# Kernel optimization log

Hardware: AMD Instinct MI355X
Metric: run time of the kernel (lower is better)

The kernel has to match this reference:

```python
"""One inference step (1 layer) of a hybrid decoder: parallel short-gated-convolution and
sliding-window GQA-with-sinks mixers sharing one combined input projection, merged by
per-channel sigmoid gates and one output projection, followed by a SwiGLU FFN.

Inputs:
  x_prompt     (BATCH, SEQ, D_MODEL)           new sequences, positions 0..SEQ-1
  x_sample     (DEC_BATCH, DEC_SEQ, D_MODEL)   new tokens at positions PAST_LEN..PAST_LEN+DEC_SEQ-1
  cache_k_win  (DEPTH, DEC_BATCH, W_BUF, N_KV_HEADS, HEAD_DIM)  last W_BUF=min(WINDOW,PAST_LEN) keys (normed, rotated)
  cache_v_win  (DEPTH, DEC_BATCH, W_BUF, N_KV_HEADS, HEAD_DIM)  last W_BUF values
  state_conv   (DEPTH, DEC_BATCH, CONV_WIDTH-1, D_CONV)          last conv input rows u = C*h
  weights (leading DEPTH axis): norm_mix, w_in, q_norm, k_norm, sinks, conv_w, w_out,
                                norm_ffn, w_gate_up, w_down
Returns tuple:
  (y_prompt (BATCH, SEQ, D_MODEL),
   y_sample (DEC_BATCH, DEC_SEQ, D_MODEL),
   prompt_k_win (DEPTH, BATCH, WINDOW, N_KV_HEADS, HEAD_DIM),
   prompt_v_win (DEPTH, BATCH, WINDOW, N_KV_HEADS, HEAD_DIM),
   prompt_conv  (DEPTH, BATCH, CONV_WIDTH-1, D_CONV),
   sample_k_win (DEPTH, DEC_BATCH, W_BUF, N_KV_HEADS, HEAD_DIM),
   sample_v_win (DEPTH, DEC_BATCH, W_BUF, N_KV_HEADS, HEAD_DIM),
   sample_conv  (DEPTH, DEC_BATCH, CONV_WIDTH-1, D_CONV))
"""
import jax, jax.numpy as jnp
from jax import lax
import numpy as np

D_MODEL = 2048
BATCH = 1
SEQ = 8192
DEPTH = 1
DEC_BATCH = 128
DEC_SEQ = 4
PAST_LEN = 8192

N_HEADS = 32
HEAD_DIM = 64
N_KV_HEADS = 4
GROUP = N_HEADS // N_KV_HEADS
D_ATTN = N_HEADS * HEAD_DIM
D_KV = N_KV_HEADS * HEAD_DIM
WINDOW = 128
BLOCK = WINDOW
D_CONV = D_MODEL
CONV_WIDTH = 3
D_FF = -(-8 * D_MODEL // (3 * 256)) * 256
ROPE_THETA = 10000.0
EPS = 1e-6
NEG_INF = -1e30
SPLIT_SIZES = (D_ATTN, D_KV, D_KV, D_CONV, D_CONV, D_CONV, D_ATTN, D_CONV)
D_IN = sum(SPLIT_SIZES)


def _rms_norm(x, g):
    x32 = x.astype(jnp.float32)
    y = x32 * lax.rsqrt(jnp.mean(x32 * x32, axis=-1, keepdims=True) + EPS)
    return (y * g.astype(jnp.float32)).astype(x.dtype)


def _rope(x, pos):
    inv = ROPE_THETA ** (-jnp.arange(0, HEAD_DIM, 2, dtype=jnp.float32) / HEAD_DIM)
    ang = pos.astype(jnp.float32)[:, None] * inv[None, :]
    cos = jnp.cos(ang)[:, None, :]
    sin = jnp.sin(ang)[:, None, :]
    x32 = x.astype(jnp.float32)
    x1, x2 = x32[..., : HEAD_DIM // 2], x32[..., HEAD_DIM // 2:]
    return jnp.concatenate([x1 * cos - x2 * sin, x2 * cos + x1 * sin], axis=-1).astype(x.dtype)


def _project(x, norm_g, w_in, q_g, k_g, pos):
    xn = _rms_norm(x, norm_g)
    z = xn @ w_in
    idx = [int(i) for i in np.cumsum(SPLIT_SIZES)[:-1]]
    q, k, v, h, b, c, ga, gc = jnp.split(z, idx, axis=-1)
    lead = x.shape[:-1]
    q = q.reshape(*lead, N_HEADS, HEAD_DIM)
    k = k.reshape(*lead, N_KV_HEADS, HEAD_DIM)
    v = v.reshape(*lead, N_KV_HEADS, HEAD_DIM)
    q = _rope(_rms_norm(q, q_g), pos)
    k = _rope(_rms_norm(k, k_g), pos)
    u = c * h
    return q, k, v, u, b, ga, gc


def _sink_attention(q, k, v, q_pos, k_pos, sinks):
    s = jnp.einsum('...qkgd,...skd->...kgqs', q, k).astype(jnp.float32) * (HEAD_DIM ** -0.5)
    rel = q_pos[..., :, None] - k_pos[..., None, :]
    valid = (rel >= 0) & (rel < WINDOW) & (k_pos[..., None, :] >= 0)
    s = jnp.where(valid[..., None, None, :, :], s, NEG_INF)
    sink = sinks.astype(jnp.float32).reshape(N_KV_HEADS, GROUP)[:, :, None, None]
    m = jnp.maximum(jnp.max(s, axis=-1, keepdims=True), sink)
    p = jnp.exp(s - m)
    p = p / (jnp.sum(p, axis=-1, keepdims=True) + jnp.exp(sink - m))
    return jnp.einsum('...kgqs,...skd->...qkgd', p.astype(v.dtype), v)


def _causal_conv(u_ext, w):
    t = u_ext.shape[1] - (CONV_WIDTH - 1)
    out = w[0] * u_ext[:, 0:t]
    for j in range(1, CONV_WIDTH):
        out = out + w[j] * u_ext[:, j:j + t]
    return out


def _merge_out(attn, conv, b, ga, gc, w_out):
    mix = jax.nn.sigmoid(ga) * attn + jax.nn.sigmoid(gc) * (b * conv)
    return mix @ w_out


def _ffn(x, norm_g, w_gate_up, w_down):
    h = _rms_norm(x, norm_g) @ w_gate_up
    g, u = jnp.split(h, 2, axis=-1)
    return (jax.nn.silu(g) * u) @ w_down


def _prompt_layer(x, norm_mix, w_in, q_norm, k_norm, sinks, conv_w, w_out, norm_ffn, w_gate_up, w_down):
    bsz, t, _ = x.shape
    pos = jnp.arange(t, dtype=jnp.int32)
    q, k, v, u, b, ga, gc = _project(x, norm_mix, w_in, q_norm, k_norm, pos)
    nb = t // BLOCK
    qb = q.reshape(bsz, nb, BLOCK, N_KV_HEADS, GROUP, HEAD_DIM)

    def band(a):
        ab = a.reshape(bsz, nb, BLOCK, N_KV_HEADS, HEAD_DIM)
        prev = jnp.pad(ab[:, :-1], ((0, 0), (1, 0), (0, 0), (0, 0), (0, 0)))
        return jnp.concatenate([prev, ab], axis=2)

    q_pos = pos.reshape(nb, BLOCK)
    k_pos = jnp.concatenate([q_pos - BLOCK, q_pos], axis=1)
    attn = _sink_attention(qb, band(k), band(v), q_pos, k_pos, sinks).reshape(bsz, t, D_ATTN)
    u_ext = jnp.pad(u, ((0, 0), (CONV_WIDTH - 1, 0), (0, 0)))
    conv = _causal_conv(u_ext, conv_w)
    y = x + _merge_out(attn, conv, b, ga, gc, w_out)
    y = y + _ffn(y, norm_ffn, w_gate_up, w_down)
    w_buf = min(WINDOW, t)
    return y, k[:, t - w_buf:], v[:, t - w_buf:], u_ext[:, -(CONV_WIDTH - 1):]


def _sample_layer(x, k_buf, v_buf, conv_buf, norm_mix, w_in, q_norm, k_norm, sinks, conv_w, w_out, norm_ffn, w_gate_up, w_down):
    nseq, t, _ = x.shape
    w_buf = k_buf.shape[1]
    pos = PAST_LEN + jnp.arange(t, dtype=jnp.int32)
    q, k, v, u, b, ga, gc = _project(x, norm_mix, w_in, q_norm, k_norm, pos)
    k_all = jnp.concatenate([k_buf.astype(k.dtype), k], axis=1)
    v_all = jnp.concatenate([v_buf.astype(v.dtype), v], axis=1)
    k_pos = jnp.concatenate([PAST_LEN - w_buf + jnp.arange(w_buf, dtype=jnp.int32), pos])
    qg = q.reshape(nseq, t, N_KV_HEADS, GROUP, HEAD_DIM)
    attn = _sink_attention(qg, k_all, v_all, pos, k_pos, sinks).reshape(nseq, t, D_ATTN)
    u_ext = jnp.concatenate([conv_buf.astype(u.dtype), u], axis=1)
    conv = _causal_conv(u_ext, conv_w)
    y = x + _merge_out(attn, conv, b, ga, gc, w_out)
    y = y + _ffn(y, norm_ffn, w_gate_up, w_down)
    return y, k_all[:, -w_buf:], v_all[:, -w_buf:], u_ext[:, -(CONV_WIDTH - 1):]


def setup_inputs(seed: int = 0) -> dict:
    key = jax.random.key(seed)
    ks = jax.random.split(key, 16)
    f32 = jnp.float32
    w_buf = min(WINDOW, PAST_LEN)
    nrm = lambda k, shape: jax.random.normal(k, shape, dtype=f32)
    return {
        'x_prompt': nrm(ks[0], (BATCH, SEQ, D_MODEL)),
        'x_sample': nrm(ks[1], (DEC_BATCH, DEC_SEQ, D_MODEL)),
        'cache_k_win': nrm(ks[2], (DEPTH, DEC_BATCH, w_buf, N_KV_HEADS, HEAD_DIM)),
        'cache_v_win': nrm(ks[3], (DEPTH, DEC_BATCH, w_buf, N_KV_HEADS, HEAD_DIM)),
        'state_conv': nrm(ks[4], (DEPTH, DEC_BATCH, CONV_WIDTH - 1, D_CONV)),
        'norm_mix': 1.0 + 0.1 * nrm(ks[5], (DEPTH, D_MODEL)),
        'w_in': nrm(ks[6], (DEPTH, D_MODEL, D_IN)) * D_MODEL ** -0.5,
        'q_norm': 1.0 + 0.1 * nrm(ks[7], (DEPTH, HEAD_DIM)),
        'k_norm': 1.0 + 0.1 * nrm(ks[8], (DEPTH, HEAD_DIM)),
        'sinks': 0.5 * nrm(ks[9], (DEPTH, N_HEADS)),
        'conv_w': nrm(ks[10], (DEPTH, CONV_WIDTH, D_CONV)) * CONV_WIDTH ** -0.5,
        'w_out': nrm(ks[11], (DEPTH, D_ATTN, D_MODEL)) * D_ATTN ** -0.5,
        'norm_ffn': 1.0 + 0.1 * nrm(ks[12], (DEPTH, D_MODEL)),
        'w_gate_up': nrm(ks[13], (DEPTH, D_MODEL, 2 * D_FF)) * D_MODEL ** -0.5,
        'w_down': nrm(ks[14], (DEPTH, D_FF, D_MODEL)) * D_FF ** -0.5,
    }


def reference(x_prompt, x_sample, cache_k_win, cache_v_win, state_conv, norm_mix, w_in, q_norm, k_norm, sinks, conv_w, w_out, norm_ffn, w_gate_up, w_down):
    yp, ys = x_prompt, x_sample
    pk, pv, pc, sk, sv, sc = [], [], [], [], [], []
    for l in range(DEPTH):
        params = (norm_mix[l], w_in[l], q_norm[l], k_norm[l], sinks[l], conv_w[l],
                  w_out[l], norm_ffn[l], w_gate_up[l], w_down[l])
        yp, k_new, v_new, c_new = _prompt_layer(yp, *params)
        pk.append(k_new); pv.append(v_new); pc.append(c_new)
        ys, k_s, v_s, c_s = _sample_layer(ys, cache_k_win[l], cache_v_win[l], state_conv[l], *params)
        sk.append(k_s); sv.append(v_s); sc.append(c_s)
    return (yp, ys, jnp.stack(pk), jnp.stack(pv), jnp.stack(pc), jnp.stack(sk), jnp.stack(sv), jnp.stack(sc))
```

## Files before the change

kernel.hip:

```cpp
#include <hip/hip_runtime.h>
#include <hip/hip_cooperative_groups.h>
#include <cstdio>
namespace cg = cooperative_groups;
#define REP_P0 1
#define REP_P1 1
#define REP_P2 1
#define REP_P3 1
#define REP_P4 1
#define REP_SYNC 0

#define LAS __attribute__((address_space(3)))
#define DI __device__ __forceinline__
typedef unsigned short bf16_t;
typedef short bf16x8 __attribute__((ext_vector_type(8)));
typedef short s16x4 __attribute__((ext_vector_type(4)));
typedef float f32x4 __attribute__((ext_vector_type(4)));
typedef float f32x16 __attribute__((ext_vector_type(16)));
typedef unsigned u32x4 __attribute__((ext_vector_type(4)));
typedef unsigned u32x2 __attribute__((ext_vector_type(2)));

constexpr int DM = 2048, TP = 8192, TS = 512, MT = TP + TS, DIN = 12800, DFF = 5632, NGU = 2 * DFF;
constexpr float EPS = 1e-6f;
constexpr int NPOS = 8196;
constexpr size_t O_YP = 0, O_YS = (size_t)TP * DM, O_PK = O_YS + (size_t)TS * DM, O_PV = O_PK + 32768, O_PC = O_PV + 32768,
                 O_SK = O_PC + 4096, O_SV = O_SK + 4194304, O_SC = O_SV + 4194304;
constexpr size_t WS_WIN = 0, WS_WOUT = WS_WIN + (size_t)DIN * DM * 2, WS_WGU = WS_WOUT + (size_t)DM * DM * 2, WS_WDN = WS_WGU + (size_t)NGU * DM * 2,
                 WS_XN = WS_WDN + (size_t)DM * DFF * 2, WS_Q = WS_XN + (size_t)MT * DM * 2, WS_K = WS_Q + (size_t)MT * DM * 2, WS_V = WS_K + (size_t)MT * 256 * 2,
                 WS_U = WS_V + (size_t)MT * 256 * 2, WS_BG = WS_U + (size_t)MT * DM * 2, WS_SGA = WS_BG + (size_t)MT * DM * 2, WS_COS = WS_SGA + (size_t)MT * DM * 2,
                 WS_SIN = WS_COS + (size_t)NPOS * 32 * 4, WS_SSQ = WS_SIN + (size_t)NPOS * 32 * 4, WS_BAR = WS_SSQ + (size_t)MT * 32 * 4, WS_END = WS_BAR + 16384;
constexpr size_t WS_MIX = WS_XN, WS_A2 = WS_Q, WS_HID = WS_U;
static_assert((size_t)MT * DFF * 2 <= 3 * (size_t)MT * DM * 2, "hidden fits in U|BG|SGA");

struct Params {
    const float *xp, *xs, *ck, *cv, *sconv, *norm_mix, *w_in, *q_norm, *k_norm, *sinks, *conv_w, *w_out, *norm_ffn, *w_gu, *w_dn;
    float* out; unsigned char* ws; long never;
};

typedef float f32x2 __attribute__((ext_vector_type(2)));
typedef __bf16 bf16x2v __attribute__((ext_vector_type(2)));
DI unsigned pk2(float lo, float hi) { const f32x2 f = {lo, hi}; return __builtin_bit_cast(unsigned, __builtin_convertvector(f, bf16x2v)); }
DI u32x2 pk4(f32x4 v) { u32x2 r; r.x = pk2(v[0], v[1]); r.y = pk2(v[2], v[3]); return r; }
DI float bf_lo(unsigned w) { return __uint_as_float(w << 16); }
DI float bf_hi(unsigned w) { return __uint_as_float(w & 0xffff0000u); }
DI f32x4 unpk4(u32x2 w) { return (f32x4){bf_lo(w.x), bf_hi(w.x), bf_lo(w.y), bf_hi(w.y)}; }
DI float sigmoidf_(float x) { return __builtin_amdgcn_rcpf(1.0f + __builtin_amdgcn_exp2f(-1.44269504089f * x)); }
DI float wave_sum(float v) {
#pragma unroll
    for (int o = 1; o < 64; o <<= 1) v += __shfl_xor(v, o);
    return v;
}


#define XB_TMO      128
#define XB_XCNT(j)  (256  + 64 * (j))
#define XB_XSUB(j)  (1280 + 64 * (j))
#define XB_XGEN(j)  (2304 + 64 * (j))
#define XB_TOP      3328
#define XB_TOPGEN   3392
#define XCD_BAR_WORDS 3456
#define XB_SPIN_CAP (1u << 20)
DI unsigned xb_ld(unsigned* p)              { return __hip_atomic_load(p, __ATOMIC_RELAXED, __HIP_MEMORY_SCOPE_AGENT); }
DI unsigned xb_add(unsigned* p, unsigned v) { return __hip_atomic_fetch_add(p, v, __ATOMIC_RELAXED, __HIP_MEMORY_SCOPE_AGENT); }
DI unsigned xb_xcc_id() { return (unsigned)__builtin_amdgcn_s_getreg((3 << 11) | 20) & 0xFu; }
#define XB_SPIN(cond, bar) do { unsigned _sp = 0; while (cond) { __builtin_amdgcn_s_sleep(1); \
    if ((++_sp & 255u) == 0u) { if (xb_ld(&(bar)[XB_TMO])) break; if (_sp > XB_SPIN_CAP) { atomicAdd(&(bar)[XB_TMO], 1u); break; } } } } while (0)
struct XcdBarrier { unsigned* bar; unsigned x; volatile LAS unsigned* st; };
DI XcdBarrier xcd_barrier_post(unsigned* bar, volatile LAS unsigned* st) {
    XcdBarrier b; b.bar = bar; b.x = xb_xcc_id(); b.st = st;
    if (threadIdx.x == 0) (void)xb_add(&bar[XB_XCNT(b.x)], 1u);
    return b;
}
DI void xcd_barrier_complete(unsigned* bar, unsigned x, unsigned& nloc, unsigned& nx) {
    const unsigned G = gridDim.x * gridDim.y * gridDim.z;
    unsigned sum, cnt, mine, sp = 0u;
    for (;;) {
        sum = 0u; cnt = 0u; mine = 0u;
#pragma unroll
        for (unsigned j = 0; j < 16; ++j) { const unsigned c = xb_ld(&bar[XB_XCNT(j)]); sum += c; cnt += (c > 0u) ? 1u : 0u; mine = (j == x) ? c : mine; }
        if (sum == G) break;
        __builtin_amdgcn_s_sleep(1);
        if ((++sp & 255u) == 0u) { if (xb_ld(&bar[XB_TMO])) break; if (sp > XB_SPIN_CAP) { atomicAdd(&bar[XB_TMO], 1u); break; } }
    }
    nloc = mine > 0u ? mine : 1u; nx = cnt > 0u ? cnt : 1u;
}
DI void xcd_barrier(const XcdBarrier& b) {
    asm volatile("s_waitcnt vmcnt(0)" ::: "memory");
    __syncthreads();
    if (threadIdx.x == 0) {
        unsigned* bar = b.bar;
        __builtin_amdgcn_s_waitcnt(0);
        unsigned nloc = b.st[0], nx = b.st[1];
        if (nloc == 0u) { xcd_barrier_complete(bar, b.x, nloc, nx); b.st[0] = nloc; b.st[1] = nx; }
        const unsigned old = xb_add(&bar[XB_XSUB(b.x)], 1u);
        const unsigned gen = old / nloc;
        if (old + 1u == (gen + 1u) * nloc) {
            __builtin_amdgcn_fence(__ATOMIC_RELEASE, "agent");
            asm volatile("s_waitcnt vmcnt(0)" ::: "memory");
            const unsigned og = xb_add(&bar[XB_TOP], 1u);
            const unsigned tg = og / nx;
            if (og + 1u == (tg + 1u) * nx) xb_add(&bar[XB_TOPGEN], 1u);
            else XB_SPIN(xb_ld(&bar[XB_TOPGEN]) == tg, bar);
            __builtin_amdgcn_fence(__ATOMIC_ACQUIRE, "agent");
            xb_add(&bar[XB_XGEN(b.x)], 1u);
            asm volatile("s_waitcnt vmcnt(0)" ::: "memory");
        } else {
            XB_SPIN(xb_ld(&bar[XB_XGEN(b.x)]) == gen, bar);
            __builtin_amdgcn_fence(__ATOMIC_ACQUIRE, "agent");
            asm volatile("s_waitcnt vmcnt(0)" ::: "memory");
        }
    }
    __syncthreads();
}

namespace pg8 {
constexpr int BM = 256, BK = 64, HALF = 128, HTB = HALF * BK * 2, STAGE_BYTES = 8 * HTB, NXCD = 8, WGM = 8;
DI int lds_byte(int r, int c) { const int st = (r >> 4) * 2 + (c >> 5), rr = r & 15, cc = c & 31, ob = rr * 64 + cc * 2; return st * 1024 + (ob ^ (((ob >> 9) & 1) << 5)); }
DI void stage_rc(int b, int& R, int& C) { const int st = b / 1024, sb = b % 1024, swz = sb ^ (((sb >> 9) & 1) << 5); R = (st >> 1) * 16 + swz / 64; C = (st & 1) * 32 + (swz % 64) / 2; }
struct Unit { int pm, pn; };
struct Gemm { const bf16_t* A; const bf16_t* Bt; int M, N, K; };
struct StaticOrder {
    int nM, nN, nwg, G, c;
    DI void init(int M, int N, int G_, int c_) { nM = M / BM; nN = N / BM; nwg = nM * nN; G = G_; c = c_; }
    DI bool next(int i, Unit& u) const {
        const long L = (long)i * G + c; if (L >= nwg) return false;
        int wgid = (int)L; { const int q = nwg / NXCD, r = nwg % NXCD, xcd = wgid % NXCD, off = wgid / NXCD; wgid = (xcd < r ? xcd * (q + 1) : r * (q + 1) + (xcd - r) * q) + off; }
        const int nig = WGM * nN, gid = wgid / nig, fm = gid * WGM, gsz = (nM - fm) < WGM ? (nM - fm) : WGM;
        u.pm = fm + ((wgid % nig) % gsz); u.pn = (wgid % nig) / gsz; return true;
    }
};

template <class Epi>
DI void gemm_phase(LAS unsigned char* lds, const Gemm g, const StaticOrder& S, const Epi& E) {
    const int tid = threadIdx.x, wid = __builtin_amdgcn_readfirstlane(tid >> 6), lane = tid & 63, wr = wid >> 2, wc = wid & 3, fr = lane & 15, fq = lane >> 4;
    const int K = g.K, nt = K / BK;
    unsigned voffA[2];
#pragma unroll
    for (int i = 0; i < 2; ++i) { int R, C; stage_rc(tid * 16 + i * 8192, R, C); voffA[i] = (unsigned)(R * K + C) * 2u; }
    const size_t kstep = (size_t)(BK * 2);
    const size_t hstep = (size_t)HALF * K * 2;
    const size_t tstep = 2 * hstep;
    const unsigned ldsw = (unsigned)wid * 1024u;
    const int aoff = lds_byte(wr * 64 + fr, fq * 8), boff = lds_byte(wc * 32 + fr, fq * 8);
#define PG8_SA(b, h) (((b) * 2 + (h)) * HTB)
#define PG8_SB(b, h) ((4 + (b) * 2 + (h)) * HTB)
#define PG8_STAGE(bufoff, gbase) do { _Pragma("unroll") for (int _i = 0; _i < 2; ++_i) \
        __builtin_amdgcn_global_load_lds((const unsigned*)((const char*)(gbase) + voffA[_i]), (LAS unsigned*)(lds + (bufoff) + ldsw + _i * 8192), 16, 0, 0); } while (0)
#define PG8_LDA(dst, b, h) do { _Pragma("unroll") for (int m = 0; m < 4; ++m) _Pragma("unroll") for (int k = 0; k < 2; ++k) dst[m][k] = *(const LAS bf16x8*)(lds + PG8_SA(b, h) + aoff + m * 2048 + k * 1024); } while (0)
#define PG8_LDB(dst, b, h) do { _Pragma("unroll") for (int n = 0; n < 2; ++n) _Pragma("unroll") for (int k = 0; k < 2; ++k) dst[n][k] = *(const LAS bf16x8*)(lds + PG8_SB(b, h) + boff + n * 2048 + k * 1024); } while (0)
#define PG8_MMA(ai, bj, At, Bt) do { __builtin_amdgcn_s_setprio(1); _Pragma("unroll") for (int m = 0; m < 4; ++m) _Pragma("unroll") for (int n = 0; n < 2; ++n) _Pragma("unroll") for (int k = 0; k < 2; ++k) \
        acc[ai][bj][m][n] = __builtin_amdgcn_mfma_f32_16x16x32_bf16(Bt[n][k], At[m][k], acc[ai][bj][m][n], 0, 0, 0); __builtin_amdgcn_s_setprio(0); } while (0)
#define PG8_WAIT_V(n) asm volatile("s_waitcnt vmcnt(" #n ")" ::: "memory")
#define PG8_WAIT_L(n) asm volatile("s_waitcnt lgkmcnt(" #n ")" ::: "memory")
#define PG8_BAR __builtin_amdgcn_s_barrier()
#define PG8_SCHED __builtin_amdgcn_sched_barrier(0)
    Unit cur, nxt; int ui = 0;
    if (!S.next(0, cur)) return;
    f32x4 acc[2][2][4][2];
#pragma unroll
    for (int a = 0; a < 2; ++a)
#pragma unroll
        for (int b = 0; b < 2; ++b)
#pragma unroll
            for (int m = 0; m < 4; ++m)
#pragma unroll
                for (int n = 0; n < 2; ++n) acc[a][b][m][n] = (f32x4){0.f, 0.f, 0.f, 0.f};
    bf16x8 At[4][2], B0[2][2], B1[2][2];
    const char* cA = (const char*)g.A + (size_t)cur.pm * tstep; const char* cB = (const char*)g.Bt + (size_t)cur.pn * tstep;
    PG8_STAGE(PG8_SB(0, 0), cB); PG8_STAGE(PG8_SA(0, 0), cA); PG8_STAGE(PG8_SB(0, 1), cB + hstep); PG8_STAGE(PG8_SA(0, 1), cA + hstep);
    if (wr == 1) PG8_BAR;
    PG8_WAIT_V(4); PG8_BAR;
    PG8_STAGE(PG8_SB(1, 0), cB + kstep); PG8_STAGE(PG8_SA(1, 0), cA + kstep); PG8_STAGE(PG8_SB(1, 1), cB + hstep + kstep);
    PG8_WAIT_V(6); PG8_BAR;
    for (;;) {
        const bool has_next = S.next(ui + 1, nxt);
        const char* nA = has_next ? (const char*)g.A + (size_t)nxt.pm * tstep : cA; const char* nB = has_next ? (const char*)g.Bt + (size_t)nxt.pn * tstep : cB;
        for (int t = 0; t < nt; t += 2) {
            const bool last = (t == nt - 2);
            const char* a1 = cA + (size_t)(t + 1) * kstep;
            const char* a2 = last ? nA : cA + (size_t)(t + 2) * kstep; const char* b2 = last ? nB : cB + (size_t)(t + 2) * kstep;
            const char* a3 = a2 + kstep; const char* b3 = b2 + kstep;
            PG8_LDB(B0, 0, 0); PG8_SCHED; PG8_LDA(At, 0, 0); PG8_STAGE(PG8_SA(1, 1), a1 + hstep);
            PG8_WAIT_L(8); PG8_BAR; PG8_WAIT_L(0); PG8_MMA(0, 0, At, B0); PG8_BAR; PG8_SCHED;
            PG8_LDB(B1, 0, 1); PG8_STAGE(PG8_SB(0, 0), b2);
            PG8_BAR; PG8_WAIT_L(0); PG8_MMA(0, 1, At, B1); PG8_BAR;
            PG8_LDA(At, 0, 1); PG8_STAGE(PG8_SA(0, 0), a2);
            PG8_BAR; PG8_WAIT_L(0); PG8_MMA(1, 0, At, B0); PG8_BAR; PG8_SCHED;
            PG8_STAGE(PG8_SB(0, 1), b2 + hstep);
            PG8_WAIT_V(6); PG8_BAR; PG8_MMA(1, 1, At, B1); PG8_BAR;
            PG8_LDB(B0, 1, 0); PG8_SCHED; PG8_LDA(At, 1, 0); PG8_STAGE(PG8_SA(0, 1), a2 + hstep);
            PG8_WAIT_L(8); PG8_BAR; PG8_WAIT_L(0); PG8_MMA(0, 0, At, B0); PG8_BAR; PG8_SCHED;
            PG8_LDB(B1, 1, 1); PG8_STAGE(PG8_SB(1, 0), b3);
            PG8_BAR; PG8_WAIT_L(0); PG8_MMA(0, 1, At, B1); PG8_BAR;
            PG8_LDA(At, 1, 1); PG8_STAGE(PG8_SA(1, 0), a3);
            PG8_BAR; PG8_WAIT_L(0); PG8_MMA(1, 0, At, B0); PG8_BAR; PG8_SCHED;
            PG8_STAGE(PG8_SB(1, 1), b3 + hstep);
            PG8_WAIT_V(6); PG8_BAR; PG8_MMA(1, 1, At, B1); PG8_BAR;
        }
        E(acc, cur, wr, wc, fr, fq);
        if (!has_next) break;
#pragma unroll
        for (int a = 0; a < 2; ++a)
#pragma unroll
            for (int b = 0; b < 2; ++b)
#pragma unroll
                for (int m = 0; m < 4; ++m)
#pragma unroll
                    for (int n = 0; n < 2; ++n) acc[a][b][m][n] = (f32x4){0.f, 0.f, 0.f, 0.f};
        cur = nxt; cA = nA; cB = nB; ++ui;
    }
    PG8_WAIT_V(0);
    if (wr == 0) PG8_BAR;
    PG8_BAR;
#undef PG8_SA
#undef PG8_SB
#undef PG8_STAGE
#undef PG8_LDA
#undef PG8_LDB
#undef PG8_MMA
#undef PG8_WAIT_V
#undef PG8_WAIT_L
#undef PG8_BAR
#undef PG8_SCHED
}
}

typedef f32x4 AccT[2][2][4][2];

DI int src_col_in(int R) {
// ... 75 lines not shown
#pragma unroll
                for (int m = 0; m < 4; ++m) {
                    const int rowT = rowT0 + 128 * ai + 16 * m;
#pragma unroll
                    for (int bj = 0; bj < 2; ++bj)
#pragma unroll
                        for (int n = 0; n < 2; ++n) { const int col = 128 * bj + 32 * wc + 16 * n + 4 * tq; const f32x4 v = acc[ai][bj][m][n];
                            *(u32x2*)(Vb + (size_t)rowT * 256 + col) = perm2(src4, pk4(v));
                            if (side) side_kv(out + O_PV, out + O_SV, rowT, col, perm4(src4, v)); }
                }
        } else if (pn < 26) {
            const int t = pn - 10;
#pragma unroll
            for (int ai = 0; ai < 2; ++ai)
#pragma unroll
                for (int m = 0; m < 4; ++m) {
                    const int rowT = rowT0 + 128 * ai + 16 * m;
#pragma unroll
                    for (int n = 0; n < 2; ++n) { const int col = 128 * t + 32 * wc + 16 * n + 4 * tq; const f32x4 v = acc[ai][0][m][n] * acc[ai][1][m][n];
                        *(u32x2*)(U + (size_t)rowT * DM + col) = perm2(src4, pk4(v));
                        if (side) { const f32x4 vt = perm4(src4, v);
                            if (rowT >= TP - 2 && rowT < TP) *(f32x4*)(out + O_PC + (size_t)(rowT - (TP - 2)) * DM + col) = vt;
                            if (rowT >= TP && ((rowT - TP) & 3) >= 2) { const int b = (rowT - TP) >> 2, i = (rowT - TP) & 3; *(f32x4*)(out + O_SC + (size_t)b * 4096 + (size_t)(i - 2) * DM + col) = vt; } } }
                }
        } else if (pn < 42) {
            const int t = pn - 26;
#pragma unroll
            for (int ai = 0; ai < 2; ++ai)
#pragma unroll
                for (int m = 0; m < 4; ++m) {
                    const int rowT = rowT0 + 128 * ai + 16 * m;
#pragma unroll
                    for (int n = 0; n < 2; ++n) { const int col = 128 * t + 32 * wc + 16 * n + 4 * tq; const f32x4 b = acc[ai][0][m][n], gc = acc[ai][1][m][n];
                        f32x4 v; v[0] = b[0] * sigmoidf_(gc[0]); v[1] = b[1] * sigmoidf_(gc[1]); v[2] = b[2] * sigmoidf_(gc[2]); v[3] = b[3] * sigmoidf_(gc[3]);
                        *(u32x2*)(BG + (size_t)rowT * DM + col) = perm2(src4, pk4(v)); }
                }
        } else {
#pragma unroll
            for (int ai = 0; ai < 2; ++ai)
#pragma unroll
                for (int m = 0; m < 4; ++m) {
                    const int rowT = rowT0 + 128 * ai + 16 * m;
#pragma unroll
                    for (int bj = 0; bj < 2; ++bj)
#pragma unroll
                        for (int n = 0; n < 2; ++n) { const int col = 256 * (pn - 42) + 128 * bj + 32 * wc + 16 * n + 4 * tq; const f32x4 a = acc[ai][bj][m][n];
                            f32x4 v; v[0] = sigmoidf_(a[0]); v[1] = sigmoidf_(a[1]); v[2] = sigmoidf_(a[2]); v[3] = sigmoidf_(a[3]);
                            *(u32x2*)(SGA + (size_t)rowT * DM + col) = perm2(src4, pk4(v)); }
                }
        }
    }
};

struct Epi3 {
    const float *xp, *xs, *gffn; float* Y; bf16_t* A2; float* SSQ;
    DI void operator()(const AccT& acc, const pg8::Unit& u, int wr, int wc, int fr, int fq) const {
        asm volatile("" : "+v"(fr), "+v"(fq));
        const int lane = fr + 16 * fq, tr = lane >> 2, tq = lane & 3, src4 = (tr + 16 * tq) * 4;
        const int rowT0 = u.pm * 256 + wr * 64 + tr, colT0 = u.pn * 256 + wc * 32 + 4 * tq;
        const float* xb = u.pm < 32 ? xp : xs - (size_t)TP * DM;
        f32x4 gv[2][2];
#pragma unroll
        for (int bj = 0; bj < 2; ++bj)
#pragma unroll
            for (int n = 0; n < 2; ++n) gv[bj][n] = *(const f32x4*)(gffn + colT0 + 128 * bj + 16 * n);
#pragma unroll
        for (int aim = 0; aim < 4; ++aim) {
            const int ai = aim >> 1, mh = (aim & 1) * 2;
            f32x4 xv[4][2][2];
#pragma unroll
            for (int m = mh; m < mh + 2; ++m)
#pragma unroll
                for (int bj = 0; bj < 2; ++bj)
#pragma unroll
                    for (int n = 0; n < 2; ++n) xv[m][bj][n] = *(const f32x4*)(xb + (size_t)(rowT0 + 128 * ai + 16 * m) * DM + colT0 + 128 * bj + 16 * n);
#pragma unroll
            for (int m = mh; m < mh + 2; ++m) {
                const int rowT = rowT0 + 128 * ai + 16 * m; float ssq = 0.f;
#pragma unroll
                for (int bj = 0; bj < 2; ++bj)
#pragma unroll
                    for (int n = 0; n < 2; ++n) { const size_t off = (size_t)rowT * DM + colT0 + 128 * bj + 16 * n;
                        const f32x4 y = xv[m][bj][n] + perm4(src4, acc[ai][bj][m][n]);
                        ssq += (y[0] * y[0] + y[1] * y[1]) + (y[2] * y[2] + y[3] * y[3]);
                        *(f32x4*)(Y + off) = y; *(u32x2*)(A2 + off) = pk4(y * gv[bj][n]); }
                ssq += __shfl_xor(ssq, 1); ssq += __shfl_xor(ssq, 2);
                if (tq == 0) SSQ[(size_t)rowT * 32 + u.pn * 4 + wc] = ssq;
            }
        }
    }
};

struct Epi4 {
    const float* SSQ; bf16_t* HID;
    DI void operator()(const AccT& acc, const pg8::Unit& u, int wr, int wc, int fr, int fq) const {
        asm volatile("" : "+v"(fr), "+v"(fq));
        const int lane = fr + 16 * fq, tr = lane >> 2, tq = lane & 3, src4 = (tr + 16 * tq) * 4;
        const int row0 = u.pm * 256 + wr * 64 + fr, rowT0 = u.pm * 256 + wr * 64 + tr, colT0 = u.pn * 128 + wc * 32 + 4 * tq;
#pragma unroll
        for (int ai = 0; ai < 2; ++ai) {
            f32x4 sp[4][2];
#pragma unroll
            for (int m = 0; m < 4; ++m) { const f32x4* q = (const f32x4*)(SSQ + (size_t)(row0 + 128 * ai + 16 * m) * 32 + 8 * fq); sp[m][0] = q[0]; sp[m][1] = q[1]; }
#pragma unroll
            for (int m = 0; m < 4; ++m) {
                const int rowT = rowT0 + 128 * ai + 16 * m;
                const f32x4 s4 = sp[m][0] + sp[m][1];
                float ss = (s4[0] + s4[1]) + (s4[2] + s4[3]);
                ss += __shfl_xor(ss, 16); ss += __shfl_xor(ss, 32);
                const float rstd = __builtin_amdgcn_rsqf(ss * (1.0f / DM) + EPS);
#pragma unroll
                for (int n = 0; n < 2; ++n) { const f32x4 g = acc[ai][0][m][n] * rstd, up = acc[ai][1][m][n] * rstd;
                    f32x4 h; h[0] = g[0] * sigmoidf_(g[0]) * up[0]; h[1] = g[1] * sigmoidf_(g[1]) * up[1]; h[2] = g[2] * sigmoidf_(g[2]) * up[2]; h[3] = g[3] * sigmoidf_(g[3]) * up[3];
                    *(u32x2*)(HID + (size_t)rowT * DFF + colT0 + 16 * n) = perm2(src4, pk4(h)); }
            }
        }
    }
};

struct Epi5 {
    float* Y;
    DI void operator()(const AccT& acc, const pg8::Unit& u, int wr, int wc, int fr, int fq) const {
        asm volatile("" : "+v"(fr), "+v"(fq));
        const int lane = fr + 16 * fq, tr = lane >> 2, tq = lane & 3, src4 = (tr + 16 * tq) * 4;
        const int rowT0 = u.pm * 256 + wr * 64 + tr, colT0 = u.pn * 256 + wc * 32 + 4 * tq;
#pragma unroll
        for (int aim = 0; aim < 4; ++aim) {
            const int ai = aim >> 1, mh = (aim & 1) * 2;
            f32x4 yv[4][2][2];
#pragma unroll
            for (int m = mh; m < mh + 2; ++m)
#pragma unroll
                for (int bj = 0; bj < 2; ++bj)
#pragma unroll
                    for (int n = 0; n < 2; ++n) yv[m][bj][n] = *(const f32x4*)(Y + (size_t)(rowT0 + 128 * ai + 16 * m) * DM + colT0 + 128 * bj + 16 * n);
#pragma unroll
            for (int m = mh; m < mh + 2; ++m)
#pragma unroll
                for (int bj = 0; bj < 2; ++bj)
#pragma unroll
                    for (int n = 0; n < 2; ++n) *(f32x4*)(Y + (size_t)(rowT0 + 128 * ai + 16 * m) * DM + colT0 + 128 * bj + 16 * n) = yv[m][bj][n] + perm4(src4, acc[ai][bj][m][n]);
        }
    }
};

DI void p0_transpose_item(const float* W, int K, int N, bf16_t* WT, int src_n0, int dst_n0, int k0, LAS float* scr, int lane) {
#pragma unroll 8
    for (int i = 0; i < 32; ++i) { const int kk = 2 * i + (lane >> 5); scr[kk * 33 + (lane & 31)] = W[(size_t)(k0 + kk) * N + src_n0 + (lane & 31)]; }
    asm volatile("s_waitcnt lgkmcnt(0)" ::: "memory");
    const int c = lane & 7;
#pragma unroll
    for (int j = 0; j < 4; ++j) { const int n = (lane >> 3) + 8 * j; const LAS float* s = scr + (8 * c) * 33 + n;
        u32x4 o; o.x = pk2(s[0 * 33], s[1 * 33]); o.y = pk2(s[2 * 33], s[3 * 33]); o.z = pk2(s[4 * 33], s[5 * 33]); o.w = pk2(s[6 * 33], s[7 * 33]);
        *(u32x4*)(WT + (size_t)(dst_n0 + n) * K + k0 + 8 * c) = o; }
    asm volatile("s_waitcnt lgkmcnt(0)" ::: "memory");
}

DI void p0_rest(const Params& p, LAS unsigned char* lds, int wid, int lane, int worker, int nworkers) {
    LAS float* scr = (LAS float*)(lds + wid * 8704);
    const int gw = worker * 8 + wid, NGW = nworkers * 8;
    bf16_t* WoutT = (bf16_t*)(p.ws + WS_WOUT); bf16_t* WguT = (bf16_t*)(p.ws + WS_WGU); bf16_t* WdnT = (bf16_t*)(p.ws + WS_WDN);
    constexpr int I_OUT = (DM / 64) * (DM / 32), I_GU = (DM / 64) * (NGU / 32), I_DN = (DFF / 64) * (DM / 32);
    for (int it = gw; it < I_OUT + I_GU + I_DN; it += NGW) {
        int r = it;
        if (r < I_OUT) { const int nblk = DM / 32, kb = r / nblk, nb = r % nblk; p0_transpose_item(p.w_out, DM, DM, WoutT, 32 * nb, 32 * nb, 64 * kb, scr, lane); continue; } r -= I_OUT;
        if (r < I_GU) { const int nblk = NGU / 32, kb = r / nblk, nb = r % nblk; p0_transpose_item(p.w_gu, DM, NGU, WguT, src_col_gu(32 * nb), 32 * nb, 64 * kb, scr, lane); continue; } r -= I_GU;
        { const int nblk = DM / 32, kb = r / nblk, nb = r % nblk; p0_transpose_item(p.w_dn, DFF, DM, WdnT, 32 * nb, 32 * nb, 64 * kb, scr, lane); }
    }
}

DI void p0_prologue(const Params& p, LAS unsigned char* lds, int wid, int lane) {
    LAS float* scr = (LAS float*)(lds + wid * 8704);
    const int gw = blockIdx.x * 8 + wid, NGW = gridDim.x * 8;
    bf16_t* WinT = (bf16_t*)(p.ws + WS_WIN);
    constexpr int I_IN = (DM / 64) * (DIN / 32);
    for (int it = gw; it < I_IN; it += NGW) { const int nblk = DIN / 32, kb = it / nblk, nb = it % nblk; p0_transpose_item(p.w_in, DM, DIN, WinT, src_col_in(32 * nb), 32 * nb, 64 * kb, scr, lane); }
    bf16_t* XN = (bf16_t*)(p.ws + WS_XN);
// ... 165 lines not shown
            const int e = tid + 512 * i, row = e >> 3, c8 = e & 7, tok = 128 * (qb - 1) + row;
            u32x4 kv = (u32x4){0u, 0u, 0u, 0u}, vv = (u32x4){0u, 0u, 0u, 0u};
            if (tok >= 0) { kv = *(const u32x4*)(Kb + (size_t)tok * 256 + kvh * 64 + 8 * c8); vv = *(const u32x4*)(Vb + (size_t)tok * 256 + kvh * 64 + 8 * c8); }
            *(LAS u32x4*)(Ks + row * KS_STRIDE + 8 * c8) = kv;
#pragma unroll
            for (int jj = 0; jj < 8; ++jj) Vt[(8 * c8 + jj) * VT_STRIDE + row] = (bf16_t)(vv[jj >> 1] >> (16 * (jj & 1)));
        }
        if (tid == 0) *cnt = 0u;
        __syncthreads();
        const int ns = (samp_next < 512) ? ((samp_next + 1 < 512) ? 2 : 1) : 0;
        for (;;) {
            unsigned t = 0; if (lane == 0) t = __hip_atomic_fetch_add(cnt, 1u, __ATOMIC_RELAXED, __HIP_MEMORY_SCOPE_WORKGROUP);
            t = __builtin_amdgcn_readfirstlane(t);
            if ((int)t >= ns + 32) break;
            if ((int)t < ns) { const int it = samp_next + (int)t; attn_chunk<true>(p, lds, 0, 0, it & 3, 0, it >> 2, lane); }
            else { const int pc = (int)t - ns; attn_chunk<false>(p, lds, qb, pc & 3, kvh, kvh * 8 + (pc >> 2), 0, lane); }
        }
        samp_next += gridDim.x * 2;
        asm volatile("s_waitcnt vmcnt(0)" ::: "memory");
        __syncthreads();
        __builtin_amdgcn_fence(__ATOMIC_ACQUIRE, "agent");
        {
            const int c8 = tid & 63, rbase = tid >> 6, col = kvh * 512 + 8 * c8;
            f32x4 w[3][2];
#pragma unroll
            for (int k = 0; k < 3; ++k) { w[k][0] = *(const f32x4*)(p.conv_w + k * DM + col); w[k][1] = *(const f32x4*)(p.conv_w + k * DM + col + 4); }
#pragma unroll
            for (int ib = 0; ib < 4; ++ib) {
                u32x4 la[4], ls[4], lb[4], l0[4], l1[4], l2[4];
#pragma unroll
                for (int ii = 0; ii < 4; ++ii) {
                    const int tok = 128 * qb + rbase + 8 * (4 * ib + ii); const size_t off = (size_t)tok * DM + col;
                    la[ii] = *(const u32x4*)(MIX + off); ls[ii] = *(const u32x4*)(SGA + off); lb[ii] = *(const u32x4*)(BG + off); l0[ii] = *(const u32x4*)(U + off);
                    l1[ii] = (u32x4){0u, 0u, 0u, 0u}; l2[ii] = (u32x4){0u, 0u, 0u, 0u};
                    if (tok >= 1) l1[ii] = *(const u32x4*)(U + off - DM);
                    if (tok >= 2) l2[ii] = *(const u32x4*)(U + off - 2 * DM);
                }
#pragma unroll
                for (int ii = 0; ii < 4; ++ii) {
                    const int tok = 128 * qb + rbase + 8 * (4 * ib + ii); const size_t off = (size_t)tok * DM + col;
                    f32x4 a0, a1, s0, s1, b0, b1, x0, x1, y0, y1, z0, z1;
                    unpk8(la[ii], a0, a1); unpk8(ls[ii], s0, s1); unpk8(lb[ii], b0, b1); unpk8(l0[ii], x0, x1); unpk8(l1[ii], y0, y1); unpk8(l2[ii], z0, z1);
                    const f32x4 m0 = s0 * a0 + b0 * (w[0][0] * z0 + w[1][0] * y0 + w[2][0] * x0);
                    const f32x4 m1 = s1 * a1 + b1 * (w[0][1] * z1 + w[1][1] * y1 + w[2][1] * x1);
                    u32x4 o; o.x = pk2(m0[0], m0[1]); o.y = pk2(m0[2], m0[3]); o.z = pk2(m1[0], m1[1]); o.w = pk2(m1[2], m1[3]);
                    *(u32x4*)(MIX + off) = o;
                }
            }
        }
    }
    for (int it = samp_next + (wid & 1); it < 512 && wid < 2; it += gridDim.x * 2) attn_chunk<true>(p, lds, 0, 0, it & 3, 0, it >> 2, lane);
}

constexpr int LDS_BYTES = pg8::STAGE_BYTES + 16;

__global__ void __launch_bounds__(512, 2) fwd_megakernel(Params p) {
    extern __shared__ __attribute__((aligned(16))) unsigned char lds_raw[];
    LAS unsigned char* lds = (LAS unsigned char*)lds_raw;
    cg::grid_group grid = cg::this_grid();
    if (p.never) grid.sync();
    if (threadIdx.x < 4) ((LAS unsigned*)(lds + pg8::STAGE_BYTES))[threadIdx.x] = 0u;
    __syncthreads();
    const XcdBarrier xb = xcd_barrier_post((unsigned*)(p.ws + WS_BAR), (volatile LAS unsigned*)(lds + pg8::STAGE_BYTES));
    const int tid = threadIdx.x, wid = __builtin_amdgcn_readfirstlane(tid >> 6), lane = tid & 63;
    const int G = gridDim.x, bid = blockIdx.x;
    unsigned char* ws = p.ws;

    for (int rep = 0; rep < REP_P0; ++rep) p0_prologue(p, lds, wid, lane);
    for (int rep = 0; rep < REP_SYNC; ++rep) xcd_barrier(xb);
    xcd_barrier(xb);
    {
        pg8::Gemm g{(const bf16_t*)(ws + WS_XN), (const bf16_t*)(ws + WS_WIN), MT, DIN, DM}; pg8::StaticOrder S; S.init(MT, DIN, G, bid);
        Epi1 E{(bf16_t*)(ws + WS_Q), (bf16_t*)(ws + WS_K), (bf16_t*)(ws + WS_V), (bf16_t*)(ws + WS_U), (bf16_t*)(ws + WS_BG), (bf16_t*)(ws + WS_SGA),
               p.q_norm, p.k_norm, (const float*)(ws + WS_COS), (const float*)(ws + WS_SIN), p.out};
        for (int rep = 0; rep < REP_P1; ++rep) pg8::gemm_phase<Epi1>(lds, g, S, E);
        {
            const int nfull = ((MT / 256) * (DIN / 256)) % G;
            if (nfull == 0) p0_rest(p, lds, wid, lane, bid, G);
            else if (bid >= nfull) p0_rest(p, lds, wid, lane, bid - nfull, G - nfull);
        }
    }
    xcd_barrier(xb);
    for (int rep = 0; rep < REP_P2; ++rep) p2_attention(p, lds, tid, wid, lane);
    xcd_barrier(xb);
    {
        pg8::Gemm g{(const bf16_t*)(ws + WS_MIX), (const bf16_t*)(ws + WS_WOUT), MT, DM, DM}; pg8::StaticOrder S; S.init(MT, DM, G, bid);
        Epi3 E{p.xp, p.xs, p.norm_ffn, p.out, (bf16_t*)(ws + WS_A2), (float*)(ws + WS_SSQ)};
        for (int rep = 0; rep < REP_P3; ++rep) pg8::gemm_phase<Epi3>(lds, g, S, E);
        {   const int nfull = ((MT / 256) * (DM / 256)) % G;
            if (nfull == 0) cache_copy(p, bid, G); else if (bid >= nfull) cache_copy(p, bid - nfull, G - nfull);
        }
    }
    xcd_barrier(xb);
    {
        pg8::Gemm g{(const bf16_t*)(ws + WS_A2), (const bf16_t*)(ws + WS_WGU), MT, NGU, DM}; pg8::StaticOrder S; S.init(MT, NGU, G, bid);
        Epi4 E{(const float*)(ws + WS_SSQ), (bf16_t*)(ws + WS_HID)};
        for (int rep = 0; rep < REP_P4; ++rep) pg8::gemm_phase<Epi4>(lds, g, S, E);
    }
    xcd_barrier(xb);
    {
        pg8::Gemm g{(const bf16_t*)(ws + WS_HID), (const bf16_t*)(ws + WS_WDN), MT, DM, DFF}; pg8::StaticOrder S; S.init(MT, DM, G, bid);
        Epi5 E{p.out};
        pg8::gemm_phase<Epi5>(lds, g, S, E);
    }
}

extern "C" void kernel_launch(void* const* d_in, const int* in_sizes, int n_in, void* d_out, int out_size, void* d_ws, size_t ws_size, hipStream_t stream) {
    static int grid = 0;
    if (!grid) {
        int dev = 0, cus = 0, per_cu = 0;
        (void)hipGetDevice(&dev);
        (void)hipDeviceGetAttribute(&cus, hipDeviceAttributeMultiprocessorCount, dev);
        (void)hipFuncSetAttribute((const void*)fwd_megakernel, hipFuncAttributeMaxDynamicSharedMemorySize, LDS_BYTES);
        (void)hipOccupancyMaxActiveBlocksPerMultiprocessor(&per_cu, (const void*)fwd_megakernel, 512, LDS_BYTES);
        if (per_cu < 1) per_cu = 1;
        grid = cus * per_cu;
        if (ws_size < WS_END) fprintf(stderr, "kernel_launch: workspace too small (%zu < %zu)\n", ws_size, (size_t)WS_END);
    }
    Params p{};
    p.xp = (const float*)d_in[0]; p.xs = (const float*)d_in[1]; p.ck = (const float*)d_in[2]; p.cv = (const float*)d_in[3]; p.sconv = (const float*)d_in[4];
    p.norm_mix = (const float*)d_in[5]; p.w_in = (const float*)d_in[6]; p.q_norm = (const float*)d_in[7]; p.k_norm = (const float*)d_in[8]; p.sinks = (const float*)d_in[9];
    p.conv_w = (const float*)d_in[10]; p.w_out = (const float*)d_in[11]; p.norm_ffn = (const float*)d_in[12]; p.w_gu = (const float*)d_in[13]; p.w_dn = (const float*)d_in[14];
    p.out = (float*)d_out; p.ws = (unsigned char*)d_ws;
    p.never = 0;
    (void)hipMemsetAsync((char*)d_ws + WS_BAR, 0, 16384, stream);
    void* args[] = {&p};
    hipError_t e = hipLaunchCooperativeKernel((const void*)fwd_megakernel, dim3(grid), dim3(512), args, LDS_BYTES, stream);
    if (e != hipSuccess) fprintf(stderr, "cooperative launch failed: %s (grid %d)\n", hipGetErrorString(e), grid);
}
```

Measured before the change: 1.261 ms.

## Split-K the sample-row tiles of out-proj and down-proj GEMMs to balance the tail

The out-projection and down-projection GEMMs have 272 output tiles for a persistent grid of about one block per CU. That leaves a tail of 16 sample-row tiles running as a nearly empty second wave. Those 16 tiles (the last 512 rows) are now split four ways along K. Each split writes fp32 partials to a new workspace buffer, and added reduce passes sum them. For out-proj the reduce also adds the residual, computes the FFN norm input and the sum of squares; for down-proj it accumulates into the output. This costs two extra grid-wide barriers, partial-buffer traffic and a small reduction pass. The leftover REP debug loops are also removed.

```diff
diff --git a/kernel.hip b/kernel.hip
--- a/kernel.hip
+++ b/kernel.hip
@@ -27,7 +27,7 @@
 constexpr size_t WS_WIN = 0, WS_WOUT = WS_WIN + (size_t)DIN * DM * 2, WS_WGU = WS_WOUT + (size_t)DM * DM * 2, WS_WDN = WS_WGU + (size_t)NGU * DM * 2,
                  WS_XN = WS_WDN + (size_t)DM * DFF * 2, WS_Q = WS_XN + (size_t)MT * DM * 2, WS_K = WS_Q + (size_t)MT * DM * 2, WS_V = WS_K + (size_t)MT * 256 * 2,
                  WS_U = WS_V + (size_t)MT * 256 * 2, WS_BG = WS_U + (size_t)MT * DM * 2, WS_SGA = WS_BG + (size_t)MT * DM * 2, WS_COS = WS_SGA + (size_t)MT * DM * 2,
-                 WS_SIN = WS_COS + (size_t)NPOS * 32 * 4, WS_SSQ = WS_SIN + (size_t)NPOS * 32 * 4, WS_BAR = WS_SSQ + (size_t)MT * 32 * 4, WS_END = WS_BAR + 16384;
+                 WS_SIN = WS_COS + (size_t)NPOS * 32 * 4, WS_SSQ = WS_SIN + (size_t)NPOS * 32 * 4, WS_BAR = WS_SSQ + (size_t)MT * 32 * 4, WS_PB = WS_BAR + 16384, WS_END = WS_PB + (size_t)4 * TS * DM * 4;
 constexpr size_t WS_MIX = WS_XN, WS_A2 = WS_Q, WS_HID = WS_U;
 static_assert((size_t)MT * DFF * 2 <= 3 * (size_t)MT * DM * 2, "hidden fits in U|BG|SGA");
 
@@ -116,23 +116,37 @@
 constexpr int BM = 256, BK = 64, HALF = 128, HTB = HALF * BK * 2, STAGE_BYTES = 8 * HTB, NXCD = 8, WGM = 8;
 DI int lds_byte(int r, int c) { const int st = (r >> 4) * 2 + (c >> 5), rr = r & 15, cc = c & 31, ob = rr * 64 + cc * 2; return st * 1024 + (ob ^ (((ob >> 9) & 1) << 5)); }
 DI void stage_rc(int b, int& R, int& C) { const int st = b / 1024, sb = b % 1024, swz = sb ^ (((sb >> 9) & 1) << 5); R = (st >> 1) * 16 + swz / 64; C = (st & 1) * 32 + (swz % 64) / 2; }
-struct Unit { int pm, pn; };
+struct Unit { int pm, pn, k0, nt, split; };
 struct Gemm { const bf16_t* A; const bf16_t* Bt; int M, N, K; };
 struct StaticOrder {
-    int nM, nN, nwg, G, c;
-    DI void init(int M, int N, int G_, int c_) { nM = M / BM; nN = N / BM; nwg = nM * nN; G = G_; c = c_; }
+    int nM, nN, nwg, G, c, ntk;
+    DI void init(int M, int N, int G_, int c_, int ntk_ = 32) { nM = M / BM; nN = N / BM; nwg = nM * nN; G = G_; c = c_; ntk = ntk_; }
+    DI void map(int L, Unit& u) const {
+        int wgid = L; { const int q = nwg / NXCD, r = nwg % NXCD, xcd = wgid % NXCD, off = wgid / NXCD; wgid = (xcd < r ? xcd * (q + 1) : r * (q + 1) + (xcd - r) * q) + off; }
+        const int nig = WGM * nN, gid = wgid / nig, fm = gid * WGM, gsz = (nM - fm) < WGM ? (nM - fm) : WGM;
+        u.pm = fm + ((wgid % nig) % gsz); u.pn = (wgid % nig) / gsz; u.k0 = 0; u.nt = ntk; u.split = -1;
+    }
+    DI bool next(int i, Unit& u) const { const long L = (long)i * G + c; if (L >= nwg) return false; map((int)L, u); return true; }
+};
+struct SplitOrder {
+    StaticOrder base;
+    DI void init(int N, int G_, int c_, int ntk_) { base.init(TP, N, G_, c_, ntk_); }
+    DI int total() const { return base.nwg + 16 * 4; }
     DI bool next(int i, Unit& u) const {
-        const long L = (long)i * G + c; if (L >= nwg) return false;
-        int wgid = (int)L; { const int q = nwg / NXCD, r = nwg % NXCD, xcd = wgid % NXCD, off = wgid / NXCD; wgid = (xcd < r ? xcd * (q + 1) : r * (q + 1) + (xcd - r) * q) + off; }
-        const int nig = WGM * nN, gid = wgid / nig, fm = gid * WGM, gsz = (nM - fm) < WGM ? (nM - fm) : WGM;
-        u.pm = fm + ((wgid % nig) % gsz); u.pn = (wgid % nig) / gsz; return true;
+        const int L = i * base.G + base.c;
+        if (L >= base.nwg + 64) return false;
+        const bool sp = L >= base.nwg;
+        Unit a; base.map(sp ? 0 : L, a);
+        const int j = L - base.nwg, tile = j >> 2, s4 = j & 3, q = base.ntk >> 2;
+        u.pm = sp ? (TP / BM + (tile >> 3)) : a.pm; u.pn = sp ? (tile & 7) : a.pn; u.nt = sp ? q : a.nt; u.k0 = sp ? s4 * q : 0; u.split = sp ? s4 : -1;
+        return true;
     }
 };
 
-template <class Epi>
-DI void gemm_phase(LAS unsigned char* lds, const Gemm g, const StaticOrder& S, const Epi& E) {
+template <class Epi, class Sched>
+DI void gemm_phase(LAS unsigned char* lds, const Gemm g, const Sched& S, const Epi& E) {
     const int tid = threadIdx.x, wid = __builtin_amdgcn_readfirstlane(tid >> 6), lane = tid & 63, wr = wid >> 2, wc = wid & 3, fr = lane & 15, fq = lane >> 4;
-    const int K = g.K, nt = K / BK;
+    const int K = g.K;
     unsigned voffA[2];
 #pragma unroll
     for (int i = 0; i < 2; ++i) { int R, C; stage_rc(tid * 16 + i * 8192, R, C); voffA[i] = (unsigned)(R * K + C) * 2u; }
@@ -165,7 +179,7 @@
 #pragma unroll
                 for (int n = 0; n < 2; ++n) acc[a][b][m][n] = (f32x4){0.f, 0.f, 0.f, 0.f};
     bf16x8 At[4][2], B0[2][2], B1[2][2];
-    const char* cA = (const char*)g.A + (size_t)cur.pm * tstep; const char* cB = (const char*)g.Bt + (size_t)cur.pn * tstep;
+    const char* cA = (const char*)g.A + (size_t)cur.pm * tstep + (size_t)cur.k0 * kstep; const char* cB = (const char*)g.Bt + (size_t)cur.pn * tstep + (size_t)cur.k0 * kstep;
     PG8_STAGE(PG8_SB(0, 0), cB); PG8_STAGE(PG8_SA(0, 0), cA); PG8_STAGE(PG8_SB(0, 1), cB + hstep); PG8_STAGE(PG8_SA(0, 1), cA + hstep);
     if (wr == 1) PG8_BAR;
     PG8_WAIT_V(4); PG8_BAR;
@@ -173,7 +187,8 @@
     PG8_WAIT_V(6); PG8_BAR;
     for (;;) {
         const bool has_next = S.next(ui + 1, nxt);
-        const char* nA = has_next ? (const char*)g.A + (size_t)nxt.pm * tstep : cA; const char* nB = has_next ? (const char*)g.Bt + (size_t)nxt.pn * tstep : cB;
+        const char* nA = has_next ? (const char*)g.A + (size_t)nxt.pm * tstep + (size_t)nxt.k0 * kstep : cA; const char* nB = has_next ? (const char*)g.Bt + (size_t)nxt.pn * tstep + (size_t)nxt.k0 * kstep : cB;
+        const int nt = cur.nt;
         for (int t = 0; t < nt; t += 2) {
             const bool last = (t == nt - 2);
             const char* a1 = cA + (size_t)(t + 1) * kstep;
@@ -355,11 +370,24 @@
     }
 };
 
+DI void store_partial(float* PB, const AccT& acc, const pg8::Unit& u, int wr, int wc, int tr, int tq, int src4) {
+    float* pb = PB + ((size_t)u.split * TS + (size_t)(u.pm * 256 - TP) + wr * 64 + tr) * DM + u.pn * 256 + wc * 32 + 4 * tq;
+#pragma unroll
+    for (int ai = 0; ai < 2; ++ai)
+#pragma unroll
+        for (int m = 0; m < 4; ++m)
+#pragma unroll
+            for (int bj = 0; bj < 2; ++bj)
+#pragma unroll
+                for (int n = 0; n < 2; ++n) *(f32x4*)(pb + (size_t)(128 * ai + 16 * m) * DM + 128 * bj + 16 * n) = perm4(src4, acc[ai][bj][m][n]);
+}
+
 struct Epi3 {
-    const float *xp, *xs, *gffn; float* Y; bf16_t* A2; float* SSQ;
+    const float *xp, *xs, *gffn; float* Y; bf16_t* A2; float* SSQ; float* PB;
     DI void operator()(const AccT& acc, const pg8::Unit& u, int wr, int wc, int fr, int fq) const {
         asm volatile("" : "+v"(fr), "+v"(fq));
         const int lane = fr + 16 * fq, tr = lane >> 2, tq = lane & 3, src4 = (tr + 16 * tq) * 4;
+        if (u.split >= 0) { store_partial(PB, acc, u, wr, wc, tr, tq, src4); return; }
         const int rowT0 = u.pm * 256 + wr * 64 + tr, colT0 = u.pn * 256 + wc * 32 + 4 * tq;
         const float* xb = u.pm < 32 ? xp : xs - (size_t)TP * DM;
         f32x4 gv[2][2];
@@ -422,10 +450,11 @@
 };
 
 struct Epi5 {
-    float* Y;
+    float* Y; float* PB;
     DI void operator()(const AccT& acc, const pg8::Unit& u, int wr, int wc, int fr, int fq) const {
         asm volatile("" : "+v"(fr), "+v"(fq));
         const int lane = fr + 16 * fq, tr = lane >> 2, tq = lane & 3, src4 = (tr + 16 * tq) * 4;
+        if (u.split >= 0) { store_partial(PB, acc, u, wr, wc, tr, tq, src4); return; }
         const int rowT0 = u.pm * 256 + wr * 64 + tr, colT0 = u.pn * 256 + wc * 32 + 4 * tq;
 #pragma unroll
         for (int aim = 0; aim < 4; ++aim) {
@@ -697,6 +726,27 @@
     for (int it = samp_next + (wid & 1); it < 512 && wid < 2; it += gridDim.x * 2) attn_chunk<true>(p, lds, 0, 0, it & 3, 0, it >> 2, lane);
 }
 
+DI void p3_reduce(const Params& p, int wid, int lane) {
+    const float* PB = (const float*)(p.ws + WS_PB); bf16_t* A2 = (bf16_t*)(p.ws + WS_A2); float* SSQ = (float*)(p.ws + WS_SSQ);
+    for (int r = blockIdx.x * 8 + wid; r < TS; r += gridDim.x * 8) {
+        const int row = TP + r; f32x4 y[8]; float s = 0.f;
+#pragma unroll
+        for (int j = 0; j < 8; ++j) { const size_t o = (size_t)r * DM + 256 * j + 4 * lane;
+            y[j] = *(const f32x4*)(p.xs + o) + ((*(const f32x4*)(PB + o) + *(const f32x4*)(PB + (size_t)TS * DM + o)) + (*(const f32x4*)(PB + (size_t)2 * TS * DM + o) + *(const f32x4*)(PB + (size_t)3 * TS * DM + o)));
+            s += (y[j][0] * y[j][0] + y[j][1] * y[j][1]) + (y[j][2] * y[j][2] + y[j][3] * y[j][3]); }
+        s = wave_sum(s);
+#pragma unroll
+        for (int j = 0; j < 8; ++j) { const int col = 256 * j + 4 * lane; *(f32x4*)(p.out + (size_t)row * DM + col) = y[j];
+            *(u32x2*)(A2 + (size_t)row * DM + col) = pk4(y[j] * *(const f32x4*)(p.norm_ffn + col)); }
+        if (lane < 32) SSQ[(size_t)row * 32 + lane] = lane == 0 ? s : 0.f;
+    }
+}
+DI void p5_reduce(const Params& p) {
+    const float* PB = (const float*)(p.ws + WS_PB);
+    for (int i = blockIdx.x * 512 + threadIdx.x; i < TS * DM / 4; i += gridDim.x * 512) { const size_t o = (size_t)i * 4; float* yp = p.out + (size_t)TP * DM + o;
+        *(f32x4*)yp = *(const f32x4*)yp + ((*(const f32x4*)(PB + o) + *(const f32x4*)(PB + (size_t)TS * DM + o)) + (*(const f32x4*)(PB + (size_t)2 * TS * DM + o) + *(const f32x4*)(PB + (size_t)3 * TS * DM + o))); }
+}
+
 constexpr int LDS_BYTES = pg8::STAGE_BYTES + 16;
 
 __global__ void __launch_bounds__(512, 2) fwd_megakernel(Params p) {
@@ -711,14 +761,13 @@
     const int G = gridDim.x, bid = blockIdx.x;
     unsigned char* ws = p.ws;
 
-    for (int rep = 0; rep < REP_P0; ++rep) p0_prologue(p, lds, wid, lane);
-    for (int rep = 0; rep < REP_SYNC; ++rep) xcd_barrier(xb);
+    p0_prologue(p, lds, wid, lane);
     xcd_barrier(xb);
     {
         pg8::Gemm g{(const bf16_t*)(ws + WS_XN), (const bf16_t*)(ws + WS_WIN), MT, DIN, DM}; pg8::StaticOrder S; S.init(MT, DIN, G, bid);
         Epi1 E{(bf16_t*)(ws + WS_Q), (bf16_t*)(ws + WS_K), (bf16_t*)(ws + WS_V), (bf16_t*)(ws + WS_U), (bf16_t*)(ws + WS_BG), (bf16_t*)(ws + WS_SGA),
                p.q_norm, p.k_norm, (const float*)(ws + WS_COS), (const float*)(ws + WS_SIN), p.out};
-        for (int rep = 0; rep < REP_P1; ++rep) pg8::gemm_phase<Epi1>(lds, g, S, E);
+        pg8::gemm_phase<Epi1, pg8::StaticOrder>(lds, g, S, E);
         {
             const int nfull = ((MT / 256) * (DIN / 256)) % G;
             if (nfull == 0) p0_rest(p, lds, wid, lane, bid, G);
@@ -726,28 +775,32 @@
         }
     }
     xcd_barrier(xb);
-    for (int rep = 0; rep < REP_P2; ++rep) p2_attention(p, lds, tid, wid, lane);
+    p2_attention(p, lds, tid, wid, lane);
     xcd_barrier(xb);
     {
-        pg8::Gemm g{(const bf16_t*)(ws + WS_MIX), (const bf16_t*)(ws + WS_WOUT), MT, DM, DM}; pg8::StaticOrder S; S.init(MT, DM, G, bid);
-        Epi3 E{p.xp, p.xs, p.norm_ffn, p.out, (bf16_t*)(ws + WS_A2), (float*)(ws + WS_SSQ)};
-        for (int rep = 0; rep < REP_P3; ++rep) pg8::gemm_phase<Epi3>(lds, g, S, E);
-        {   const int nfull = ((MT / 256) * (DM / 256)) % G;
+        pg8::Gemm g{(const bf16_t*)(ws + WS_MIX), (const bf16_t*)(ws + WS_WOUT), MT, DM, DM}; pg8::SplitOrder S; S.init(DM, G, bid, DM / 64);
+        Epi3 E{p.xp, p.xs, p.norm_ffn, p.out, (bf16_t*)(ws + WS_A2), (float*)(ws + WS_SSQ), (float*)(ws + WS_PB)};
+        pg8::gemm_phase<Epi3, pg8::SplitOrder>(lds, g, S, E);
+        {   const int nfull = S.total() % G;
             if (nfull == 0) cache_copy(p, bid, G); else if (bid >= nfull) cache_copy(p, bid - nfull, G - nfull);
         }
     }
+    xcd_barrier(xb);
+    p3_reduce(p, wid, lane);
     xcd_barrier(xb);
     {
         pg8::Gemm g{(const bf16_t*)(ws + WS_A2), (const bf16_t*)(ws + WS_WGU), MT, NGU, DM}; pg8::StaticOrder S; S.init(MT, NGU, G, bid);
         Epi4 E{(const float*)(ws + WS_SSQ), (bf16_t*)(ws + WS_HID)};
-        for (int rep = 0; rep < REP_P4; ++rep) pg8::gemm_phase<Epi4>(lds, g, S, E);
+        pg8::gemm_phase<Epi4, pg8::StaticOrder>(lds, g, S, E);
     }
     xcd_barrier(xb);
     {
-        pg8::Gemm g{(const bf16_t*)(ws + WS_HID), (const bf16_t*)(ws + WS_WDN), MT, DM, DFF}; pg8::StaticOrder S; S.init(MT, DM, G, bid);
-        Epi5 E{p.out};
-        pg8::gemm_phase<Epi5>(lds, g, S, E);
-    }
+        pg8::Gemm g{(const bf16_t*)(ws + WS_HID), (const bf16_t*)(ws + WS_WDN), MT, DM, DFF}; pg8::SplitOrder S; S.init(DM, G, bid, DFF / 64);
+        Epi5 E{p.out, (float*)(ws + WS_PB)};
+        pg8::gemm_phase<Epi5, pg8::SplitOrder>(lds, g, S, E);
+    }
+    xcd_barrier(xb);
+    p5_reduce(p);
 }
 
 extern "C" void kernel_launch(void* const* d_in, const int* in_sizes, int n_in, void* d_out, int out_size, void* d_ws, size_t ws_size, hipStream_t stream) {
```

Result: faster. 1.189 ms (-5.7%).
